# Performance work log

Hardware: AMD Instinct MI355X
Metric: run time of the kernel (lower is better)

## Reference

```python
import math
import jax
import jax.numpy as jnp
from jax import lax

D_MODEL = 1024
BATCH = 8
SEQ = 4096
DEPTH = 4

MEM_LEN = 256
MAX_POS_OFFSET = 4096

DN_HEADS = 4
DN_HEAD_DIM = 128
DN_KEY_DIM = DN_HEADS * DN_HEAD_DIM
DN_QKV_DIM = 3 * DN_KEY_DIM
DN_CONV = 4
DN_CHUNK = 64

SW_HEADS = 8
SW_HEAD_DIM = 64
SW_DIM = SW_HEADS * SW_HEAD_DIM
SW_BRANCHES = ((128, 1), (512, 4), (2048, 16))
SW_BLOCK = 128
ROPE_THETA = 10000.0

IN_SPLITS = (DN_QKV_DIM, DN_KEY_DIM, DN_HEADS, DN_HEADS, SW_DIM, SW_DIM, SW_DIM)
HYB_IN = sum(IN_SPLITS)
HYB_MIX = DN_KEY_DIM + SW_DIM

S5_GROUP = 16
S5_GROUPS = D_MODEL // S5_GROUP
S5_STATE = 64

X_HEADS = 4
X_HEAD_DIM = D_MODEL // X_HEADS

FFN_HIDDEN = -(-8 * D_MODEL // (3 * 256)) * 256

N_EVEN = (DEPTH + 1) // 2
N_ODD = DEPTH // 2
DEEPNORM_ALPHA = (2 * DEPTH) ** 0.25
DEEPNORM_BETA = (8 * DEPTH) ** -0.25
LN_EPS = 1e-5
RMS_EPS = 1e-6


def _split_points(sizes):
    pts, acc = [], 0
    for s in sizes[:-1]:
        acc += s
        pts.append(acc)
    return pts


def layer_norm(x, g, b):
    xf = x.astype(jnp.float32)
    mu = xf.mean(-1, keepdims=True)
    var = jnp.square(xf - mu).mean(-1, keepdims=True)
    return (xf - mu) * lax.rsqrt(var + LN_EPS) * g.astype(jnp.float32) + b.astype(jnp.float32)


def post_norm(h, sub, g, b):
    return layer_norm(DEEPNORM_ALPHA * h.astype(jnp.float32) + sub.astype(jnp.float32), g, b).astype(h.dtype)


def rms_norm(x, g):
    xf = x.astype(jnp.float32)
    return xf * lax.rsqrt(jnp.mean(xf * xf, -1, keepdims=True) + RMS_EPS) * g.astype(jnp.float32)


def l2_normalize(x):
    xf = x.astype(jnp.float32)
    return xf * lax.rsqrt(jnp.sum(xf * xf, -1, keepdims=True) + RMS_EPS)


def causal_depthwise_conv(x, w):
    k, c = w.shape
    return lax.conv_general_dilated(
        x, w.astype(x.dtype)[:, None, :], window_strides=(1,), padding=[(k - 1, 0)],
        dimension_numbers=('NWC', 'WIO', 'NWC'), feature_group_count=c)


def rope(x, pos):
    d = x.shape[-1]
    inv_freq = ROPE_THETA ** (-jnp.arange(0, d, 2, dtype=jnp.float32) / d)
    ang = pos.astype(jnp.float32)[..., None] * inv_freq
    cos, sin = jnp.cos(ang)[:, :, None, :], jnp.sin(ang)[:, :, None, :]
    xf = x.astype(jnp.float32)
    x1, x2 = xf[..., : d // 2], xf[..., d // 2:]
    return jnp.concatenate([x1 * cos - x2 * sin, x2 * cos + x1 * sin], -1).astype(x.dtype)


def gated_delta_rule(q, k, v, g, beta):
    bsz, s, h, dk = q.shape
    dv = v.shape[-1]
    c = DN_CHUNK
    n = s // c

    def chunk(t):
        return t.reshape(bsz, n, c, h, -1).transpose(0, 3, 1, 2, 4)

    q = chunk(q) * (dk ** -0.5)
    k = chunk(k)
    v = chunk(v)
    g = jnp.cumsum(chunk(g[..., None])[..., 0], axis=-1)
    beta = chunk(beta[..., None])[..., 0]
    causal = jnp.tril(jnp.ones((c, c), dtype=bool))
    strict = jnp.tril(jnp.ones((c, c), dtype=bool), -1)
    decay = jnp.exp(jnp.where(causal, g[..., :, None] - g[..., None, :], -jnp.inf))
    k_beta = k * beta[..., None]
    lower = jnp.where(strict, jnp.einsum('bhnid,bhnjd->bhnij', k_beta, k), 0.0) * decay
    eye = jnp.eye(c, dtype=jnp.float32)
    rhs = jnp.concatenate([v * beta[..., None], k_beta * jnp.exp(g)[..., None]], axis=-1)
    sol = lax.linalg.triangular_solve(lower + eye, rhs, left_side=True, lower=True,
                                      unit_diagonal=True)
    u, w = sol[..., :dv], sol[..., dv:]
    intra = jnp.einsum('bhnid,bhnjd->bhnij', q, k) * decay
    q_dec = q * jnp.exp(g)[..., None]
    g_last = g[..., -1]
    k_dec = k * jnp.exp(g_last[..., None] - g)[..., None]

    def step(state, inp):
        q_c, w_c, u_c, k_c, a_c, gl = inp
        v_new = u_c - jnp.einsum('bhcd,bhde->bhce', w_c, state)
        out = (jnp.einsum('bhcd,bhde->bhce', q_c, state)
               + jnp.einsum('bhij,bhje->bhie', a_c, v_new))
        state = state * jnp.exp(gl)[..., None, None] + jnp.einsum('bhcd,bhce->bhde', k_c, v_new)
        return state, out

    xs = tuple(jnp.moveaxis(t, 2, 0) for t in (q_dec, w, u, k_dec, intra, g_last))
    state0 = jnp.zeros((bsz, h, dk, dv), jnp.float32)
    _, out = lax.scan(step, state0, xs)
    return out.transpose(1, 0, 3, 2, 4).reshape(bsz, s, h, dv)


def gated_deltanet(qkv, z, b_logit, a_logit, conv_w, a_log, dt_bias, norm_g):
    bsz, s, _ = qkv.shape
    qkv = jax.nn.silu(causal_depthwise_conv(qkv, conv_w))
    q, k, v = jnp.split(qkv, [DN_KEY_DIM, 2 * DN_KEY_DIM], axis=-1)
    heads = lambda t: t.reshape(bsz, s, DN_HEADS, DN_HEAD_DIM)
    q = l2_normalize(heads(q))
    k = l2_normalize(heads(k))
    v = heads(v).astype(jnp.float32)
    beta = jax.nn.sigmoid(b_logit.astype(jnp.float32))
    g = -jnp.exp(a_log.astype(jnp.float32)) * jax.nn.softplus(
        a_logit.astype(jnp.float32) + dt_bias.astype(jnp.float32))
    o = gated_delta_rule(q, k, v, g, beta)
    o = rms_norm(o, norm_g) * jax.nn.silu(heads(z).astype(jnp.float32))
    return o.reshape(bsz, s, DN_KEY_DIM)


def dilated_branch(q, k, v, window, dilation):
    bsz, s, h, d = q.shape
    steps = window // dilation
    span = dilation * SW_BLOCK
    s_pad = -(-s // span) * span
    length = s_pad // dilation
    nb = length // SW_BLOCK

    def to_blocks(t):
        t = jnp.pad(t, ((0, 0), (0, s_pad - s), (0, 0), (0, 0)))
        t = t.reshape(bsz, length, dilation, h, -1).transpose(0, 2, 1, 3, 4)
        return t.reshape(bsz, dilation, nb, SW_BLOCK, h, -1)

    def with_prev(t):
        prev = jnp.pad(t, ((0, 0), (0, 0), (1, 0), (0, 0), (0, 0), (0, 0)))[:, :, :-1]
        return jnp.concatenate([prev, t], axis=3)

    def from_blocks(t):
        t = t.reshape(bsz, dilation, length, h, -1).transpose(0, 2, 1, 3, 4)
        return t.reshape(bsz, s_pad, h, -1)[:, :s]

    qb = to_blocks(q)
    kw = with_prev(to_blocks(k))
    vw = with_prev(to_blocks(v))
    scores = jnp.einsum('brnqhd,brnkhd->brnhqk', qb, kw,
                        preferred_element_type=jnp.float32) * (d ** -0.5)
    qi = jnp.arange(SW_BLOCK)[:, None] + SW_BLOCK
    kj = jnp.arange(2 * SW_BLOCK)[None, :]
    dist = qi - kj
    blk = jnp.arange(nb)[:, None, None]
    valid = (dist >= 0) & (dist <= steps) & (blk * SW_BLOCK + kj - SW_BLOCK >= 0)
    scores = jnp.where(valid[None, None, :, None], scores, -jnp.inf)
    m = scores.max(-1, keepdims=True)
    p = jnp.exp(scores - m)
    l = p.sum(-1)
    o = jnp.einsum('brnhqk,brnkhd->brnqhd', p, vw.astype(jnp.float32))
    o = o / jnp.swapaxes(l, -1, -2)[..., None]
    lse = jnp.swapaxes(m[..., 0] + jnp.log(l), -1, -2)
    return from_blocks(o), from_blocks(lse[..., None])[..., 0]


def dilated_attention(q, k, v, pos):
    q = rope(q, pos)
    k = rope(k, pos)
    outs, lses = [], []
    for window, dilation in SW_BRANCHES:
        o, lse = dilated_branch(q, k, v, window, dilation)
        outs.append(o)
        lses.append(lse)
    wts = jax.nn.softmax(jnp.stack(lses), axis=0)[..., None]
    return jnp.sum(jnp.stack(outs) * wts, axis=0)


def delta_dilated_mixer(h, positions, w_in, conv_w, a_log, dt_bias, norm_g, w_out):
    bsz, s, _ = h.shape
    proj = h @ w_in
    dn_qkv, dn_z, dn_b, dn_a, sw_q, sw_k, sw_v = jnp.split(proj, _split_points(IN_SPLITS), axis=-1)
    a_out = gated_deltanet(dn_qkv, dn_z, dn_b, dn_a, conv_w, a_log, dt_bias, norm_g)
    heads = lambda t: t.reshape(bsz, s, SW_HEADS, SW_HEAD_DIM)
    b_out = dilated_attention(heads(sw_q), heads(sw_k), heads(sw_v), positions).reshape(bsz, s, SW_DIM)
    mixed = jnp.concatenate([a_out, b_out], axis=-1).astype(h.dtype)
    return mixed @ w_out


def _lin_rec_combine(e1, e2):
    a1, b1 = e1
    a2, b2 = e2
    return a1 * a2, a2 * b1 + b2


def s5_mixer(u, a_re, a_im, log_dt, b_re, b_im, c_re, c_im, d_skip, w_o, w_g):
    bsz, s, d = u.shape
    uf = u.astype(jnp.float32)
    ug = uf.reshape(bsz, s, S5_GROUPS, S5_GROUP)
    f32 = jnp.float32
    a = lax.complex(a_re.astype(f32), a_im.astype(f32))
    dt = jnp.exp(log_dt.astype(f32))[:, None]
    a_bar = jnp.exp(a * dt)
    b_bar = ((a_bar - 1.0) / a)[..., None] * lax.complex(b_re.astype(f32), b_im.astype(f32))
    bu = jnp.einsum('gph,bsgh->bsgp', b_bar, ug.astype(jnp.complex64))
    a_seq = jnp.broadcast_to(a_bar, (1, s) + a_bar.shape)
    _, states = lax.associative_scan(_lin_rec_combine, (a_seq, bu), axis=1)
    y = (jnp.einsum('ghp,bsgp->bsgh', c_re.astype(f32), states.real)
         - jnp.einsum('ghp,bsgp->bsgh', c_im.astype(f32), states.imag))
    y = y.reshape(bsz, s, d) + d_skip.astype(f32) * uf
    hid = jax.nn.gelu(y).astype(u.dtype)
    return (hid @ w_o) * jax.nn.sigmoid(hid @ w_g)


def memory_cross_attention(h, mem, wq, wk, wv, wo):
    bsz, s, _ = h.shape
    m = mem.shape[1]
    q = (h @ wq).reshape(bsz, s, X_HEADS, X_HEAD_DIM)
    k = (mem @ wk).reshape(bsz, m, X_HEADS, X_HEAD_DIM)
    v = (mem @ wv).reshape(bsz, m, X_HEADS, X_HEAD_DIM)
    scores = jnp.einsum('bqhd,bkhd->bhqk', q, k, preferred_element_type=jnp.float32) * (X_HEAD_DIM ** -0.5)
    p = jax.nn.softmax(scores, axis=-1)
    o = jnp.einsum('bhqk,bkhd->bqhd', p, v.astype(jnp.float32)).reshape(bsz, s, D_MODEL)
    return o.astype(h.dtype) @ wo


def swiglu(h, wg, wu, wd):
    return (jax.nn.silu(h @ wg) * (h @ wu)) @ wd


def setup_inputs(seed: int = 0) -> dict:
    key = jax.random.key(seed)
    keys = iter(jax.random.split(key, 48))
    f32 = jnp.float32

    def nrm(shape, scale):
        return jax.random.normal(next(keys), shape, f32) * scale

    def uni(shape, lo, hi):
        return jax.random.uniform(next(keys), shape, f32, lo, hi)

    def gain(shape):
        return 1.0 + nrm(shape, 0.02)
# ... rest of the reference not shown
```

## Files before the change

### kernel.hip

```cpp
#include <hip/hip_runtime.h>
#include <hip/hip_cooperative_groups.h>
#include <cstdio>
namespace cg = cooperative_groups;
#ifndef USE_XATTN_MFMA
#define USE_XATTN_MFMA 1
#endif
#ifndef USE_S5_GEMM
#define USE_S5_GEMM 1
#endif
#ifndef USE_DIL_MFMA
#define USE_DIL_MFMA 1
#endif

typedef unsigned short bf16_t;
using bf16x8 = __attribute__((ext_vector_type(8))) short;
using f32x4 = __attribute__((ext_vector_type(4))) float;
#define DI __device__ __forceinline__

constexpr int T_ = 32768, S_ = 4096;
constexpr size_t MiB = (size_t)1 << 20;
constexpr size_t SZ_SQ = (size_t)1024 * 1024, SZ_WIN = (size_t)3712 * 1024, SZ_GLU = (size_t)2048 * 1024,
                 SZ_GU = (size_t)5632 * 1024, SZ_WD = (size_t)1024 * 2816;
constexpr size_t SZ_COMMON = 4 * SZ_SQ + SZ_GU + SZ_WD;
constexpr size_t W_EVEN0 = 4 * SZ_COMMON;
constexpr size_t W_ODD0 = W_EVEN0 + 2 * (SZ_WIN + SZ_SQ);
constexpr float ALPHA = 1.681792830507429f;

constexpr size_t OFF_W = 0;
constexpr size_t OFF_ROPE = 125 * MiB;
constexpr size_t OFF_HB = 133 * MiB;
constexpr size_t OFF_KX = 197 * MiB;
constexpr size_t OFF_VX = 201 * MiB;
constexpr size_t OFF_BIG = 205 * MiB;
constexpr size_t OFF_BAR = 511 * MiB;
constexpr size_t OFF_DNQKV = OFF_BIG;
constexpr size_t OFF_Z = OFF_BIG + 96 * MiB;
constexpr size_t OFF_SWQ = OFF_BIG + 128 * MiB;
constexpr size_t OFF_SWK = OFF_BIG + 160 * MiB;
constexpr size_t OFF_SWV = OFF_BIG + 192 * MiB;
constexpr size_t OFF_LOGIT = OFF_BIG + 224 * MiB;
constexpr size_t OFF_QD = OFF_BIG + 225 * MiB;
constexpr size_t OFF_KD = OFF_BIG + 257 * MiB;
constexpr size_t OFF_INTRA = OFF_BIG + 289 * MiB;
constexpr size_t OFF_WB = OFF_HB;
constexpr size_t OFF_UB = OFF_HB + 32 * MiB;
constexpr size_t OFF_EG = OFF_KX;
constexpr size_t OFF_XQ = OFF_BIG;
constexpr size_t OFF_XO = OFF_BIG + 64 * MiB;
constexpr size_t OFF_ACT = OFF_BIG;
constexpr size_t OFF_HID = OFF_BIG;
constexpr size_t OFF_SIN = OFF_BIG + 64 * MiB;
constexpr size_t OFF_KTAB = OFF_BIG + 80 * MiB;
constexpr size_t OFF_ETAB = OFF_BIG + 82 * MiB;
constexpr size_t OFF_GTAB = OFF_BIG + 90 * MiB;
constexpr size_t OFF_AL = OFF_BIG + 98 * MiB;

struct Params {
  const float* x; const float* mem; const int* pos;
  const float* hyb_w_in; const float* dn_conv_w; const float* dn_a_log; const float* dn_dt_bias; const float* dn_norm_g; const float* hyb_w_out;
  const float* s5_a_re; const float* s5_a_im; const float* s5_log_dt; const float* s5_b_re; const float* s5_b_im; const float* s5_c_re; const float* s5_c_im;
  const float* s5_d; const float* s5_glu_wo; const float* s5_glu_wg;
  const float* ln_mix_g; const float* ln_mix_b;
  const float* xq_w; const float* xk_w; const float* xv_w; const float* xo_w; const float* ln_x_g; const float* ln_x_b;
  const float* ffn_wg; const float* ffn_wu; const float* ffn_wd; const float* ln_ffn_g; const float* ln_ffn_b;
  float* out; char* ws;
};

DI int TID() { int t = threadIdx.x; asm volatile("" : "+v"(t)); return t; }
DI int BID() { int t = blockIdx.x; asm volatile("" : "+s"(t)); return t; }
DI int GDIM() { int t = gridDim.x; asm volatile("" : "+s"(t)); return t; }
DI bf16_t f2bf(float x) { unsigned u = __float_as_uint(x); u += 0x7fffu + ((u >> 16) & 1u); return (bf16_t)(u >> 16); }
DI float bf2f(bf16_t v) { return __uint_as_float(((unsigned)v) << 16); }
DI unsigned pack2(float a, float b) { return (unsigned)f2bf(a) | ((unsigned)f2bf(b) << 16); }
using u32x4 = __attribute__((ext_vector_type(4))) unsigned;
using u32x2 = __attribute__((ext_vector_type(2))) unsigned;
DI bf16x8 pack8(f32x4 a, f32x4 b) {
  u32x4 t; t[0] = pack2(a[0], a[1]); t[1] = pack2(a[2], a[3]); t[2] = pack2(b[0], b[1]); t[3] = pack2(b[2], b[3]);
  return __builtin_bit_cast(bf16x8, t);
}
#define MFMA16(a, b, c) __builtin_amdgcn_mfma_f32_16x16x32_bf16((a), (b), (c), 0, 0, 0)
DI int kperm(int x) { return (x & ~31) | (((x >> 2) & 3) * 8 + ((x >> 4) & 1) * 4 + (x & 3)); }
DI float wave_sum(float v) { for (int o = 32; o > 0; o >>= 1) v += __shfl_xor(v, o); return v; }
DI float wave_max(float v) { for (int o = 32; o > 0; o >>= 1) v = fmaxf(v, __shfl_xor(v, o)); return v; }
DI float sigmoidf_(float x) { return 1.f / (1.f + __expf(-x)); }
DI float siluf_(float x) { return x * sigmoidf_(x); }
DI float softplusf_(float x) { return fmaxf(x, 0.f) + log1pf(__expf(-fabsf(x))); }
DI float gelu_tanh(float x) { float u = 0.7978845608028654f * (x + 0.044715f * x * x * x); return 0.5f * x * (1.f + tanhf(u)); }

template <class CM>
DI void transpose_job(bf16_t* dst, int Ndst, int K, int srcStride, CM colptr, float* tile) {
  const int ntk = K / 64, ntiles = (Ndst / 64) * ntk;
  const int tid = TID();
  for (int tl = BID(); tl < ntiles; tl += GDIM()) {
    const int r0 = (tl / ntk) * 64, k0 = (tl % ntk) * 64;
    const int q4 = tid & 15, kl0 = tid >> 4;
    const float* cp = colptr(r0 + 4 * q4);
    float4 v[4];
#pragma unroll
    for (int i = 0; i < 4; ++i) v[i] = cp ? *(const float4*)(cp + (size_t)(k0 + kl0 + 16 * i) * srcStride) : make_float4(0.f, 0.f, 0.f, 0.f);
#pragma unroll
    for (int i = 0; i < 4; ++i) {
      float* t = tile + (kl0 + 16 * i) * 65 + 4 * q4;
      t[0] = v[i].x; t[1] = v[i].y; t[2] = v[i].z; t[3] = v[i].w;
    }
    __syncthreads();
#pragma unroll
    for (int i = 0; i < 2; ++i) {
      const int c = tid + 256 * i, rr = c >> 3, kc = (c & 7) * 8;
      const float* t = tile + kc * 65 + rr;
      uint4 o;
      o.x = pack2(t[0], t[65]); o.y = pack2(t[2 * 65], t[3 * 65]); o.z = pack2(t[4 * 65], t[5 * 65]); o.w = pack2(t[6 * 65], t[7 * 65]);
      *(uint4*)(dst + (size_t)(r0 + rr) * K + k0 + kc) = o;
    }
    __syncthreads();
  }
}

DI void phase_prologue(const Params& p, float* smem) {
  bf16_t* W = (bf16_t*)(p.ws + OFF_W);
  for (int l = 0; l < 4; ++l) {
    bf16_t* wc = W + (size_t)l * SZ_COMMON;
    const float* s;
    s = p.xq_w + (size_t)l * SZ_SQ; transpose_job(wc, 1024, 1024, 1024, [=](int r) { return s + r; }, smem);
    s = p.xk_w + (size_t)l * SZ_SQ; transpose_job(wc + SZ_SQ, 1024, 1024, 1024, [=](int r) { return s + r; }, smem);
    s = p.xv_w + (size_t)l * SZ_SQ; transpose_job(wc + 2 * SZ_SQ, 1024, 1024, 1024, [=](int r) { return s + r; }, smem);
    s = p.xo_w + (size_t)l * SZ_SQ; transpose_job(wc + 3 * SZ_SQ, 1024, 1024, 1024, [=](int r) { return s + r; }, smem);
    {
      const float* g = p.ffn_wg + (size_t)l * 1024 * 2816; const float* u = p.ffn_wu + (size_t)l * 1024 * 2816;
      transpose_job(wc + 4 * SZ_SQ, 5632, 1024, 2816, [=](int r) { int c = (r >> 5) * 16 + (r & 15); return ((r >> 4) & 1) ? (u + c) : (g + c); }, smem);
    }
    s = p.ffn_wd + (size_t)l * 2816 * 1024; transpose_job(wc + 4 * SZ_SQ + SZ_GU, 1024, 2816, 1024, [=](int r) { return s + r; }, smem);
  }
  for (int i = 0; i < 2; ++i) {
    bf16_t* we = W + W_EVEN0 + (size_t)i * (SZ_WIN + SZ_SQ);
    const float* s = p.hyb_w_in + (size_t)i * 1024 * 3592;
    transpose_job(we, 3712, 1024, 3592, [=](int r) -> const float* {
      if (r < 2048) return s + r;
      if (r < 3584) return s + r + 8;
      if (r < 3592) return s + 2048 + (r - 3584);
      return nullptr; }, smem);
    const float* s2 = p.hyb_w_out + (size_t)i * SZ_SQ;
    transpose_job(we + SZ_WIN, 1024, 1024, 1024, [=](int r) { return s2 + r; }, smem);
    bf16_t* wo = W + W_ODD0 + (size_t)i * SZ_GLU;
    const float* a = p.s5_glu_wo + (size_t)i * SZ_SQ; const float* b = p.s5_glu_wg + (size_t)i * SZ_SQ;
    transpose_job(wo, 2048, 1024, 1024, [=](int r) { int c = (r >> 5) * 16 + (r & 15); return ((r >> 4) & 1) ? (b + c) : (a + c); }, smem);
  }
  const size_t gtid = (size_t)BID() * 256 + TID(), gsz = (size_t)GDIM() * 256;
  bf16_t* hb = (bf16_t*)(p.ws + OFF_HB);
  for (size_t i = gtid; i < (size_t)T_ * 256; i += gsz) {
    float4 v = ((const float4*)p.x)[i];
    ((float4*)p.out)[i] = v;
    uint2 o; o.x = pack2(v.x, v.y); o.y = pack2(v.z, v.w);
    ((uint2*)hb)[i] = o;
  }
  float* rc = (float*)(p.ws + OFF_ROPE); float* rs = rc + (size_t)T_ * 32;
  for (size_t i = gtid; i < (size_t)T_ * 32; i += gsz) {
    int t = (int)(i >> 5), j = (int)(i & 31);
    float invf = (float)exp(-(double)(2 * j) / 64.0 * 9.210340371976184);
    float ang = (float)p.pos[t] * invf;
    double a = (double)ang;
    double k = rint(a * 0.15915494309189535);
    float r = (float)(a - k * 6.283185307179586);
    rc[i] = cosf(r); rs[i] = sinf(r);
  }
}

constexpr int LDT = 72;
template <class AL, class BL, class EP>
DI void gemm_tile(int m0, int n0, int nks, AL aload, BL bload, EP epi, bf16_t* smem) {
  bf16_t* As = smem; bf16_t* Bs = smem + 2 * 128 * LDT;
  const int tid = TID(), lane = tid & 63, wave = tid >> 6;
  const int wm = wave >> 1, wn = wave & 1, l15 = lane & 15, quad = lane >> 4;
  const int lrow = tid >> 3, lkc = (tid & 7) * 8;
  f32x4 acc[4][4];
#pragma unroll
  for (int i = 0; i < 4; ++i)
#pragma unroll
    for (int j = 0; j < 4; ++j) acc[i][j] = f32x4{0.f, 0.f, 0.f, 0.f};
  uint4 ra0[4], rb0[4], ra1[4], rb1[4];
#pragma unroll
  for (int i = 0; i < 4; ++i) { ra0[i] = aload(m0 + lrow + 32 * i, 0, lkc); rb0[i] = bload(n0 + lrow + 32 * i, 0, lkc); }
#pragma unroll
  for (int i = 0; i < 4; ++i) { ra1[i] = aload(m0 + lrow + 32 * i, 1, lkc); rb1[i] = bload(n0 + lrow + 32 * i, 1, lkc); }
#pragma unroll
  for (int i = 0; i < 4; ++i) {
    *(uint4*)(As + (lrow + 32 * i) * LDT + lkc) = ra0[i];
    *(uint4*)(Bs + (lrow + 32 * i) * LDT + lkc) = rb0[i];
  }
  __syncthreads();
  auto compute = [&](int cur) {
    const bf16_t* Ab = As + cur * 128 * LDT; const bf16_t* Bb = Bs + cur * 128 * LDT;
#pragma unroll
    for (int kk = 0; kk < 2; ++kk) {
      bf16x8 a[4], b[4];
#pragma unroll
      for (int mt = 0; mt < 4; ++mt) a[mt] = *(const bf16x8*)(Ab + (wm * 64 + mt * 16 + l15) * LDT + kk * 32 + quad * 8);
#pragma unroll
      for (int nt = 0; nt < 4; ++nt) b[nt] = *(const bf16x8*)(Bb + (wn * 64 + nt * 16 + l15) * LDT + kk * 32 + quad * 8);
#pragma unroll
      for (int mt = 0; mt < 4; ++mt)
#pragma unroll
        for (int nt = 0; nt < 4; ++nt) acc[mt][nt] = __builtin_amdgcn_mfma_f32_16x16x32_bf16(b[nt], a[mt], acc[mt][nt], 0, 0, 0);
    }
  };
  for (int ks = 0; ks < nks; ks += 2) {
    if (ks + 2 < nks) {
#pragma unroll
      for (int i = 0; i < 4; ++i) { ra0[i] = aload(m0 + lrow + 32 * i, ks + 2, lkc); rb0[i] = bload(n0 + lrow + 32 * i, ks + 2, lkc); }
    }
    compute(0);
#pragma unroll
    for (int i = 0; i < 4; ++i) {
      *(uint4*)(As + 128 * LDT + (lrow + 32 * i) * LDT + lkc) = ra1[i];
      *(uint4*)(Bs + 128 * LDT + (lrow + 32 * i) * LDT + lkc) = rb1[i];
    }
    __syncthreads();
    if (ks + 3 < nks) {
#pragma unroll
      for (int i = 0; i < 4; ++i) { ra1[i] = aload(m0 + lrow + 32 * i, ks + 3, lkc); rb1[i] = bload(n0 + lrow + 32 * i, ks + 3, lkc); }
    }
    compute(1);
    if (ks + 2 < nks) {
#pragma unroll
      for (int i = 0; i < 4; ++i) {
        *(uint4*)(As + (lrow + 32 * i) * LDT + lkc) = ra0[i];
        *(uint4*)(Bs + (lrow + 32 * i) * LDT + lkc) = rb0[i];
      }
    }
    __syncthreads();
  }
  epi(acc, m0 + wm * 64, n0 + wn * 64);
}

DI void tile_of(int w, int mtiles, int ntiles, int xcd, int& m0, int& n0) {
  const int mper = mtiles >> 3, full = mper * 8;
  int gidx = w / full;
  const int ngroups = (ntiles + 7) >> 3;
  if (gidx > ngroups - 1) gidx = ngroups - 1;
  const int rest = w - gidx * full;
  const int wg = min(8, ntiles - 8 * gidx);
  const int ml = rest / wg, ni = 8 * gidx + (rest - ml * wg);
  m0 = (ml * 8 + xcd) * 128; n0 = ni * 128;
}
template <class AL, class BL, class EP>
DI void gemm_stream(int mtiles, int ntiles, int nks, AL aload, BL bload, EP epi, bf16_t* smem) {
  const int xcd = BID() & 7, slot = BID() >> 3, nslot = GDIM() >> 3;
  const int per = (mtiles >> 3) * ntiles;
  if (slot >= per) return;
  bf16_t* As = smem; bf16_t* Bs = smem + 2 * 128 * LDT;
  const int tid = TID(), lane = tid & 63, wave = tid >> 6;
  const int wm = wave >> 1, wc = wave & 1, l15 = lane & 15, quad = lane >> 4;
  const int lrow = tid >> 3, lkc = (tid & 7) * 8;
  f32x4 acc[4][4];
  uint4 ra0[4], rb0[4], ra1[4], rb1[4];
  int w = slot;
  int m0, n0;
  tile_of(w, mtiles, ntiles, xcd, m0, n0);
#pragma unroll
  for (int i = 0; i < 4; ++i) { ra0[i] = aload(m0 + lrow + 32 * i, 0, lkc); rb0[i] = bload(n0 + lrow + 32 * i, 0, lkc); }
#pragma unroll
  for (int i = 0; i < 4; ++i) { ra1[i] = aload(m0 + lrow + 32 * i, 1, lkc); rb1[i] = bload(n0 + lrow + 32 * i, 1, lkc); }
#pragma unroll
  for (int i = 0; i < 4; ++i) {
    *(uint4*)(As + (lrow + 32 * i) * LDT + lkc) = ra0[i];
    *(uint4*)(Bs + (lrow + 32 * i) * LDT + lkc) = rb0[i];
  }
  __syncthreads();
  auto compute = [&](int cur) {
    const bf16_t* Ab = As + cur * 128 * LDT; const bf16_t* Bb = Bs + cur * 128 * LDT;
#pragma unroll
    for (int kk = 0; kk < 2; ++kk) {
      bf16x8 a[4], b[4];
#pragma unroll
      for (int mt = 0; mt < 4; ++mt) a[mt] = *(const bf16x8*)(Ab + (wm * 64 + mt * 16 + l15) * LDT + kk * 32 + quad * 8);
#pragma unroll
      for (int nt = 0; nt < 4; ++nt) b[nt] = *(const bf16x8*)(Bb + (wc * 64 + nt * 16 + l15) * LDT + kk * 32 + quad * 8);
#pragma unroll
      for (int mt = 0; mt < 4; ++mt)
#pragma unroll
        for (int nt = 0; nt < 4; ++nt) acc[mt][nt] = __builtin_amdgcn_mfma_f32_16x16x32_bf16(b[nt], a[mt], acc[mt][nt], 0, 0, 0);
    }
  };
  for (;;) {
    const int wnext = w + nslot;
    const bool has_next = wnext < per;
    int m1 = 0, n1 = 0;
    if (has_next) tile_of(wnext, mtiles, ntiles, xcd, m1, n1);
#pragma unroll
    for (int i = 0; i < 4; ++i)
#pragma unroll
      for (int j = 0; j < 4; ++j) acc[i][j] = f32x4{0.f, 0.f, 0.f, 0.f};
    for (int ks = 0; ks < nks; ks += 2) {
      const bool in2 = ks + 2 < nks;
      if (in2 || has_next) {
        const int mm = in2 ? m0 : m1, nn = in2 ? n0 : n1, kq = in2 ? ks + 2 : 0;
#pragma unroll
        for (int i = 0; i < 4; ++i) { ra0[i] = aload(mm + lrow + 32 * i, kq, lkc); rb0[i] = bload(nn + lrow + 32 * i, kq, lkc); }
      }
      compute(0);
#pragma unroll
      for (int i = 0; i < 4; ++i) {
        *(uint4*)(As + 128 * LDT + (lrow + 32 * i) * LDT + lkc) = ra1[i];
        *(uint4*)(Bs + 128 * LDT + (lrow + 32 * i) * LDT + lkc) = rb1[i];
      }
      __syncthreads();
      if (in2 || has_next) {
        const int mm = in2 ? m0 : m1, nn = in2 ? n0 : n1, kq = in2 ? ks + 3 : 1;
#pragma unroll
        for (int i = 0; i < 4; ++i) { ra1[i] = aload(mm + lrow + 32 * i, kq, lkc); rb1[i] = bload(nn + lrow + 32 * i, kq, lkc); }
      }
      compute(1);
      if (in2 || has_next) {
#pragma unroll
        for (int i = 0; i < 4; ++i) {
          *(uint4*)(As + (lrow + 32 * i) * LDT + lkc) = ra0[i];
          *(uint4*)(Bs + (lrow + 32 * i) * LDT + lkc) = rb0[i];
        }
      }
      __syncthreads();
    }
    epi(acc, m0 + wm * 64, n0 + wc * 64);
    if (!has_next) break;
    w = wnext; m0 = m1; n0 = n1;
  }
}

template <class F>
DI void for_tiles(int mtiles, int ntiles, F f) {
  const int xcd = BID() & 7, slot = BID() >> 3, nslot = GDIM() >> 3;
  const int per = (mtiles >> 3) * ntiles;
  for (int w = slot; w < per; w += nslot) {
    int mi = w / ntiles, ni = w - mi * ntiles;
    f((mi * 8 + xcd), ni);
  }
}

#define EPI_LOOP for (int mt = 0; mt < 4; ++mt) for (int nt = 0; nt < 4; ++nt) for (int r = 0; r < 4; ++r)

DI void epi_resid(const Params& p, f32x4 (&acc)[4][4], int rb, int cb) {
  const int lane = TID() & 63, l15 = lane & 15, quad = lane >> 4;
#pragma unroll
  for (int mt = 0; mt < 4; ++mt)
#pragma unroll
    for (int nt = 0; nt < 4; ++nt) {
      float4* ptr = (float4*)(p.out + (size_t)(rb + mt * 16 + l15) * 1024 + cb + nt * 16 + quad * 4);
      float4 h = *ptr;
      h.x = ALPHA * h.x + acc[mt][nt][0]; h.y = ALPHA * h.y + acc[mt][nt][1]; h.z = ALPHA * h.z + acc[mt][nt][2]; h.w = ALPHA * h.w + acc[mt][nt][3];
      *ptr = h;
    }
}
DI void epi_bf16(bf16_t* dst, int ld, f32x4 (&acc)[4][4], int rb, int cb) {
  const int lane = TID() & 63, l15 = lane & 15, quad = lane >> 4;
#pragma unroll
  for (int mt = 0; mt < 4; ++mt)
#pragma unroll
    for (int nt = 0; nt < 4; ++nt) {
      u32x2 v; v[0] = pack2(acc[mt][nt][0], acc[mt][nt][1]); v[1] = pack2(acc[mt][nt][2], acc[mt][nt][3]);
      *(u32x2*)(dst + (size_t)(rb + mt * 16 + l15) * ld + cb + nt * 16 + quad * 4) = v;
    }
}

struct PlainLoad {
  const bf16_t* base; int ld;
  DI uint4 operator()(int row, int ks, int kc) const { return *(const uint4*)((const char*)base + (unsigned)((row * ld + ks * 64 + kc) * 2)); }
};

DI void phase_proj(const Params& p, int i, bf16_t* smem) {
  const bf16_t* W = (const bf16_t*)(p.ws + OFF_W) + W_EVEN0 + (size_t)i * (SZ_WIN + SZ_SQ);
  PlainLoad al{(const bf16_t*)(p.ws + OFF_HB), 1024}, bl{W, 1024};
  bf16_t* dnqkv = (bf16_t*)(p.ws + OFF_DNQKV); bf16_t* z = (bf16_t*)(p.ws + OFF_Z);
  bf16_t* swq = (bf16_t*)(p.ws + OFF_SWQ); bf16_t* swk = (bf16_t*)(p.ws + OFF_SWK); bf16_t* swv = (bf16_t*)(p.ws + OFF_SWV);
  float* logit = (float*)(p.ws + OFF_LOGIT);
  const float* rc = (const float*)(p.ws + OFF_ROPE); const float* rs = rc + (size_t)T_ * 32;
  {
    gemm_stream(256, 29, 16, al, bl, [&](f32x4 (&acc)[4][4], int rb, int cb) {
      const int lane = TID() & 63, l15 = lane & 15, quad = lane >> 4;
      if (cb < 1536) epi_bf16(dnqkv, 1536, acc, rb, cb);
      else if (cb < 2048) epi_bf16(z, 512, acc, rb, cb - 1536);
      else if (cb < 3072) {
        bf16_t* dst = (cb < 2560) ? swq : swk; const int c0 = (cb < 2560) ? cb - 2048 : cb - 2560;
#pragma unroll
        for (int mt = 0; mt < 4; ++mt) {
          const int row = rb + mt * 16 + l15;
#pragma unroll
          for (int nt = 0; nt < 2; ++nt) {
            const int d = nt * 16 + quad * 4;
            const float4 c = *(const float4*)(rc + (size_t)row * 32 + d), sn = *(const float4*)(rs + (size_t)row * 32 + d);
            const f32x4 x1 = acc[mt][nt], x2 = acc[mt][nt + 2];
            u32x2 o1, o2;
            o1[0] = pack2(x1[0] * c.x - x2[0] * sn.x, x1[1] * c.y - x2[1] * sn.y); o1[1] = pack2(x1[2] * c.z - x2[2] * sn.z, x1[3] * c.w - x2[3] * sn.w);
            o2[0] = pack2(x2[0] * c.x + x1[0] * sn.x, x2[1] * c.y + x1[1] * sn.y); o2[1] = pack2(x2[2] * c.z + x1[2] * sn.z, x2[3] * c.w + x1[3] * sn.w);
            *(u32x2*)(dst + (size_t)row * 512 + c0 + d) = o1;
            *(u32x2*)(dst + (size_t)row * 512 + c0 + d + 32) = o2;
          }
        }
      } else if (cb < 3584) epi_bf16(swv, 512, acc, rb, cb - 3072);
      else if (cb == 3584) {
        if (quad < 2) {
#pragma unroll
          for (int mt = 0; mt < 4; ++mt)
            *(float4*)(logit + (size_t)(rb + mt * 16 + l15) * 8 + quad * 4) = make_float4(acc[mt][0][0], acc[mt][0][1], acc[mt][0][2], acc[mt][0][3]);
        }
      }
    }, smem);
  }
}

DI void phase_dil_attn(const Params& p, int first, int nblk);

DI void phase_dn_prep(const Params& p, int i, char* smem) {
  bf16_t* qs = (bf16_t*)smem; bf16_t* ks = qs + 64 * 136; bf16_t* vs = ks + 64 * 136;
  float* Lm = (float*)(smem + 3 * 17408); float* beta = Lm + 64 * 68; float* gcum = beta + 64; float* egc = gcum + 64;
  const bf16_t* dnqkv = (const bf16_t*)(p.ws + OFF_DNQKV);
  const float* logit = (const float*)(p.ws + OFF_LOGIT);
  bf16_t* qd_g = (bf16_t*)(p.ws + OFF_QD); bf16_t* kd_g = (bf16_t*)(p.ws + OFF_KD); bf16_t* in_g = (bf16_t*)(p.ws + OFF_INTRA);
  bf16_t* w_g = (bf16_t*)(p.ws + OFF_WB); bf16_t* u_g = (bf16_t*)(p.ws + OFF_UB); float* eg_g = (float*)(p.ws + OFF_EG);
  const float* cw = p.dn_conv_w + (size_t)i * 4 * 1536;
  const int tid = TID(), wave = tid >> 6, lane = tid & 63, l15 = lane & 15, quad = lane >> 4;
  const float QS = 0.08838834764831845f;
  for (int item = BID(); item < 2048; item += GDIM()) {
    const int b = item >> 8, h = (item >> 6) & 3, n = item & 63;
    const int t0 = b * 4096 + n * 64, s0 = n * 64;
    const float A = __expf(p.dn_a_log[i * 4 + h]), dtb = p.dn_dt_bias[i * 4 + h];
    {
      float cw0[3][4], cw1[3][4], x0[3][4], x1[3][4];
#pragma unroll
      for (int which = 0; which < 3; ++which)
#pragma unroll
        for (int j = 0; j < 4; ++j) {
          const int col = which * 512 + h * 128 + lane * 2;
          cw0[which][j] = cw[j * 1536 + col]; cw1[which][j] = cw[j * 1536 + col + 1];
        }
      const int ilb = wave * 16;
#pragma unroll
      for (int which = 0; which < 3; ++which)
#pragma unroll
        for (int j = 0; j < 3; ++j) {
          const int sq = s0 + ilb - 3 + j;
          unsigned v = 0u;
          if (sq >= 0) v = *(const unsigned*)(dnqkv + (size_t)(t0 + ilb - 3 + j) * 1536 + which * 512 + h * 128 + lane * 2);
          x0[which][j + 1] = bf2f((bf16_t)(v & 0xffff)); x1[which][j + 1] = bf2f((bf16_t)(v >> 16));
        }
#pragma unroll 4
      for (int tt = 0; tt < 16; ++tt) {
        const int il = ilb + tt;
#pragma unroll
        for (int which = 0; which < 3; ++which) {
          x0[which][0] = x0[which][1]; x0[which][1] = x0[which][2]; x0[which][2] = x0[which][3];
          x1[which][0] = x1[which][1]; x1[which][1] = x1[which][2]; x1[which][2] = x1[which][3];
          const unsigned v = *(const unsigned*)(dnqkv + (size_t)(t0 + il) * 1536 + which * 512 + h * 128 + lane * 2);
          x0[which][3] = bf2f((bf16_t)(v & 0xffff)); x1[which][3] = bf2f((bf16_t)(v >> 16));
          float y0 = cw0[which][0] * x0[which][0] + cw0[which][1] * x0[which][1] + cw0[which][2] * x0[which][2] + cw0[which][3] * x0[which][3];
          float y1 = cw1[which][0] * x1[which][0] + cw1[which][1] * x1[which][1] + cw1[which][2] * x1[which][2] + cw1[which][3] * x1[which][3];
          y0 = siluf_(y0); y1 = siluf_(y1);
          if (which < 2) {
            float ss = wave_sum(y0 * y0 + y1 * y1);
            float sc = rsqrtf(ss + 1e-6f);
            y0 *= sc; y1 *= sc;
          }
          bf16_t* dst = (which == 0) ? qs : (which == 1 ? ks : vs);
          *(unsigned*)(dst + il * 136 + lane * 2) = pack2(y0, y1);
        }
      }
    }
    if (wave == 0) {
      const size_t row = (size_t)(t0 + lane);
      const float bl = logit[row * 8 + h], al = logit[row * 8 + 4 + h];
      float g = -A * softplusf_(al + dtb);
#pragma unroll
      for (int o = 1; o < 64; o <<= 1) { float v = __shfl_up(g, o); if (lane >= o) g += v; }
// ... 471 lines not shown
    });
  }
}


DI void phase_xattn(const Params& p, bf16_t* smem) {
  const int tid = TID(), wave = tid >> 6, lane = tid & 63, l15 = lane & 15, quad = lane >> 4;
  const bf16_t* q = (const bf16_t*)(p.ws + OFF_XQ); const bf16_t* kx = (const bf16_t*)(p.ws + OFF_KX); const bf16_t* vxT = (const bf16_t*)(p.ws + OFF_VX);
  bf16_t* xo = (bf16_t*)(p.ws + OFF_XO);
  uint4 rg0, rg1, rg2, rg3, rg4, rg5, rg6, rg7;
#define XA_KLOAD(c_) do { const bf16_t* s_ = kx + (size_t)(b * 256 + (c_) * 64 + (tid >> 5)) * 1024 + h * 256 + (tid & 31) * 8; \
    rg0 = *(const uint4*)(s_); rg1 = *(const uint4*)(s_ + 8 * 1024); rg2 = *(const uint4*)(s_ + 16 * 1024); rg3 = *(const uint4*)(s_ + 24 * 1024); \
    rg4 = *(const uint4*)(s_ + 32 * 1024); rg5 = *(const uint4*)(s_ + 40 * 1024); rg6 = *(const uint4*)(s_ + 48 * 1024); rg7 = *(const uint4*)(s_ + 56 * 1024); } while (0)
#define XA_KSTORE(buf_) do { bf16_t* d_ = (buf_) + (tid >> 5) * 264 + (tid & 31) * 8; \
    *(uint4*)(d_) = rg0; *(uint4*)(d_ + 8 * 264) = rg1; *(uint4*)(d_ + 16 * 264) = rg2; *(uint4*)(d_ + 24 * 264) = rg3; \
    *(uint4*)(d_ + 32 * 264) = rg4; *(uint4*)(d_ + 40 * 264) = rg5; *(uint4*)(d_ + 48 * 264) = rg6; *(uint4*)(d_ + 56 * 264) = rg7; } while (0)
#define XA_VLOAD(c_) do { const bf16_t* s_ = vxT + ((size_t)((b * 4 + h) * 256 + (tid >> 3))) * 256 + (c_) * 64 + (tid & 7) * 8; \
    rg0 = *(const uint4*)(s_); rg1 = *(const uint4*)(s_ + 32 * 256); rg2 = *(const uint4*)(s_ + 64 * 256); rg3 = *(const uint4*)(s_ + 96 * 256); \
    rg4 = *(const uint4*)(s_ + 128 * 256); rg5 = *(const uint4*)(s_ + 160 * 256); rg6 = *(const uint4*)(s_ + 192 * 256); rg7 = *(const uint4*)(s_ + 224 * 256); } while (0)
#define XA_VSTORE(buf_) do { bf16_t* d_ = (buf_) + (tid >> 3) * 72 + (tid & 7) * 8; \
    *(uint4*)(d_) = rg0; *(uint4*)(d_ + 32 * 72) = rg1; *(uint4*)(d_ + 64 * 72) = rg2; *(uint4*)(d_ + 96 * 72) = rg3; \
    *(uint4*)(d_ + 128 * 72) = rg4; *(uint4*)(d_ + 160 * 72) = rg5; *(uint4*)(d_ + 192 * 72) = rg6; *(uint4*)(d_ + 224 * 72) = rg7; } while (0)
  for (int item = BID(); item < 2048; item += GDIM()) {
    const int b = item >> 8, h = (item >> 6) & 3, qb = item & 63;
    const size_t tq = (size_t)b * 4096 + qb * 64 + wave * 16 + l15;
    XA_KLOAD(0);
    bf16x8 qf[8];
#pragma unroll
    for (int ks = 0; ks < 8; ++ks) qf[ks] = *(const bf16x8*)(q + tq * 1024 + h * 256 + ks * 32 + quad * 8);
    XA_KSTORE(smem);
    __syncthreads();
    f32x4 s[16];
#pragma unroll
    for (int c = 0; c < 4; ++c) {
      const bf16_t* cur = smem + (c & 1) * 18432; bf16_t* nxt = smem + ((c + 1) & 1) * 18432;
      if (c < 3) XA_KLOAD(c + 1); else XA_VLOAD(0);
#pragma unroll
      for (int m4 = 0; m4 < 4; ++m4) {
        f32x4 a = {0.f, 0.f, 0.f, 0.f};
#pragma unroll
        for (int ks = 0; ks < 8; ++ks) a = MFMA16(*(const bf16x8*)(cur + (m4 * 16 + l15) * 264 + ks * 32 + quad * 8), qf[ks], a);
        s[c * 4 + m4] = a;
      }
      if (c < 3) XA_KSTORE(nxt); else XA_VSTORE(nxt);
      __syncthreads();
    }
    float m = -1e30f;
#pragma unroll
    for (int mt = 0; mt < 16; ++mt)
#pragma unroll
      for (int r = 0; r < 4; ++r) m = fmaxf(m, s[mt][r]);
    m = fmaxf(m, __shfl_xor(m, 16)); m = fmaxf(m, __shfl_xor(m, 32));
    const float c1 = 0.0625f * 1.4426950408889634f;
    float l = 0.f;
#pragma unroll
    for (int mt = 0; mt < 16; ++mt)
#pragma unroll
      for (int r = 0; r < 4; ++r) { float pv = exp2f((s[mt][r] - m) * c1); s[mt][r] = pv; l += pv; }
    l += __shfl_xor(l, 16); l += __shfl_xor(l, 32);
    f32x4 o[16];
#pragma unroll
    for (int dt = 0; dt < 16; ++dt) o[dt] = f32x4{0.f, 0.f, 0.f, 0.f};
#pragma unroll
    for (int c = 0; c < 4; ++c) {
      const bf16_t* cur = smem + (c & 1) * 18432; bf16_t* nxt = smem + ((c + 1) & 1) * 18432;
      if (c < 3) XA_VLOAD(c + 1);
#pragma unroll
      for (int s2 = 0; s2 < 2; ++s2) {
        const bf16x8 pf = pack8(s[4 * c + 2 * s2], s[4 * c + 2 * s2 + 1]);
#pragma unroll
        for (int dt = 0; dt < 16; ++dt) o[dt] = MFMA16(*(const bf16x8*)(cur + (dt * 16 + l15) * 72 + s2 * 32 + quad * 8), pf, o[dt]);
      }
      if (c < 3) XA_VSTORE(nxt);
      __syncthreads();
    }
    const float il = 1.f / l;
#pragma unroll
    for (int dt = 0; dt < 16; ++dt) {
      u32x2 v; v[0] = pack2(o[dt][0] * il, o[dt][1] * il); v[1] = pack2(o[dt][2] * il, o[dt][3] * il);
      *(u32x2*)(xo + tq * 1024 + h * 256 + dt * 16 + quad * 4) = v;
    }
  }
}

template <int R, int NT>
DI void dil_branch(const bf16_t* swk, const bf16_t* swv, size_t rowbase, int h, int tok0, const bf16x8 (&qf)[2], float& m, float& l, f32x4 (&o)[4],
                   int l15, int quad) {
  constexpr int U = 16 / R, W = 128 * R;
  f32x4 s[NT];
#pragma unroll
  for (int kt = 0; kt < NT; ++kt) {
    int kap = tok0 - W + R * (kt * 16 + l15);
    kap = min(max(kap, 0), 4095);
    const bf16_t* kp = swk + (rowbase + kap) * 512 + h * 64 + quad * 8;
    f32x4 a = {0.f, 0.f, 0.f, 0.f};
    a = MFMA16(*(const bf16x8*)kp, qf[0], a);
    a = MFMA16(*(const bf16x8*)(kp + 32), qf[1], a);
    s[kt] = a;
    if ((kt & 3) == 3) __builtin_amdgcn_sched_barrier(0);
  }
  float mx = m;
  const float c1 = 0.125f * 1.4426950408889634f;
#pragma unroll
  for (int kt = 0; kt < NT; ++kt)
#pragma unroll
    for (int r2 = 0; r2 < 4; ++r2) {
      const int c = kt * 16 + quad * 4 + r2;
      const int dist = U * l15 + 128 - c;
      const int kap = tok0 - W + R * c;
      const bool ok = (dist >= 0) && (dist <= 128) && (kap >= 0);
      const float v = ok ? s[kt][r2] * c1 : -1e30f;
      s[kt][r2] = v; mx = fmaxf(mx, v);
    }
  mx = fmaxf(mx, __shfl_xor(mx, 16)); mx = fmaxf(mx, __shfl_xor(mx, 32));
  const float corr = exp2f(m - mx);
  m = mx; l *= corr;
#pragma unroll
  for (int dt = 0; dt < 4; ++dt) { o[dt][0] *= corr; o[dt][1] *= corr; o[dt][2] *= corr; o[dt][3] *= corr; }
#pragma unroll
  for (int kt = 0; kt < NT; ++kt)
#pragma unroll
    for (int r2 = 0; r2 < 4; ++r2) { float pv = exp2f(s[kt][r2] - mx); s[kt][r2] = pv; l += pv; }
  constexpr int NS = (NT + 1) / 2;
#pragma unroll
  for (int s2 = 0; s2 < NS; ++s2) {
    const f32x4 z4 = {0.f, 0.f, 0.f, 0.f};
    const bf16x8 pf = pack8(s[2 * s2], (2 * s2 + 1 < NT) ? s[(2 * s2 + 1 < NT) ? 2 * s2 + 1 : 0] : z4);
    u32x2 vv[8];
#pragma unroll
    for (int j = 0; j < 8; ++j) {
      const int c = (2 * s2 + (j >> 2)) * 16 + quad * 4 + (j & 3);
      int kap = tok0 - W + R * c;
      kap = min(max(kap, 0), 4095);
      vv[j] = *(const u32x2*)(swv + (rowbase + kap) * 512 + h * 64 + 4 * l15);
    }
#pragma unroll
    for (int t4 = 0; t4 < 4; ++t4) {
      u32x4 t;
#pragma unroll
      for (int m = 0; m < 4; ++m) {
        const unsigned a = vv[2 * m][t4 >> 1], b2 = vv[2 * m + 1][t4 >> 1];
        t[m] = (t4 & 1) ? ((a >> 16) | (b2 & 0xffff0000u)) : ((a & 0xffffu) | (b2 << 16));
      }
      o[t4] = MFMA16(__builtin_bit_cast(bf16x8, t), pf, o[t4]);
    }
    __builtin_amdgcn_sched_barrier(0);
  }
}

DI void phase_dil_attn(const Params& p, int first, int nblk) {
  const int wave = TID() >> 6, lane = TID() & 63, l15 = lane & 15, quad = lane >> 4;
  bf16_t* swq = (bf16_t*)(p.ws + OFF_SWQ); const bf16_t* swk = (const bf16_t*)(p.ws + OFF_SWK); const bf16_t* swv = (const bf16_t*)(p.ws + OFF_SWV);
  for (int item = first; item < 4096; item += nblk) {
    const int b = item >> 9, h = (item >> 6) & 7, G = (item >> 2) & 15, sub = item & 3;
    const int tok0 = G * 256 + sub * 4 + wave;
    const size_t rowbase = (size_t)b * 4096;
    const size_t tq = rowbase + tok0 + 16 * l15;
    bf16x8 qf[2];
    qf[0] = *(const bf16x8*)(swq + tq * 512 + h * 64 + quad * 8);
    qf[1] = *(const bf16x8*)(swq + tq * 512 + h * 64 + 32 + quad * 8);
    float m = -1e30f, l = 0.f;
    f32x4 o[4];
#pragma unroll
    for (int dt = 0; dt < 4; ++dt) o[dt] = f32x4{0.f, 0.f, 0.f, 0.f};
    dil_branch<16, 9>(swk, swv, rowbase, h, tok0, qf, m, l, o, l15, quad);
    dil_branch<4, 12>(swk, swv, rowbase, h, tok0, qf, m, l, o, l15, quad);
    dil_branch<1, 24>(swk, swv, rowbase, h, tok0, qf, m, l, o, l15, quad);
    l += __shfl_xor(l, 16); l += __shfl_xor(l, 32);
    const float il = 1.f / l;
    u32x4 w0, w1;
    w0[0] = pack2(o[0][0] * il, o[1][0] * il); w0[1] = pack2(o[2][0] * il, o[3][0] * il);
    w0[2] = pack2(o[0][1] * il, o[1][1] * il); w0[3] = pack2(o[2][1] * il, o[3][1] * il);
    w1[0] = pack2(o[0][2] * il, o[1][2] * il); w1[1] = pack2(o[2][2] * il, o[3][2] * il);
    w1[2] = pack2(o[0][3] * il, o[1][3] * il); w1[3] = pack2(o[2][3] * il, o[3][3] * il);
    *(u32x4*)(swq + tq * 512 + h * 64 + quad * 16) = w0;
    *(u32x4*)(swq + tq * 512 + h * 64 + quad * 16 + 8) = w1;
  }
}

DI void phase_xo(const Params& p, int l, bf16_t* smem) {
  const bf16_t* wc = (const bf16_t*)(p.ws + OFF_W) + (size_t)l * SZ_COMMON + 3 * SZ_SQ;
  PlainLoad al{(const bf16_t*)(p.ws + OFF_XO), 1024}, bl{wc, 1024};
  {
    gemm_stream(256, 8, 16, al, bl, [&](f32x4 (&acc)[4][4], int rb, int cb) { epi_resid(p, acc, rb, cb); }, smem);
  }
}

DI void phase_ffn_gu(const Params& p, int l, bf16_t* smem) {
  const bf16_t* W = (const bf16_t*)(p.ws + OFF_W) + (size_t)l * SZ_COMMON + 4 * SZ_SQ;
  PlainLoad al{(const bf16_t*)(p.ws + OFF_HB), 1024}, bl{W, 1024};
  bf16_t* act = (bf16_t*)(p.ws + OFF_ACT);
  {
    gemm_stream(256, 44, 16, al, bl, [&](f32x4 (&acc)[4][4], int rb, int cb) {
      const int lane = TID() & 63, l15 = lane & 15, quad = lane >> 4;
#pragma unroll
      for (int mt = 0; mt < 4; ++mt)
#pragma unroll
        for (int np = 0; np < 2; ++np) {
          u32x2 v;
          v[0] = pack2(siluf_(acc[mt][2 * np][0]) * acc[mt][2 * np + 1][0], siluf_(acc[mt][2 * np][1]) * acc[mt][2 * np + 1][1]);
          v[1] = pack2(siluf_(acc[mt][2 * np][2]) * acc[mt][2 * np + 1][2], siluf_(acc[mt][2 * np][3]) * acc[mt][2 * np + 1][3]);
          *(u32x2*)(act + (size_t)(rb + mt * 16 + l15) * 2816 + (cb >> 1) + np * 16 + quad * 4) = v;
        }
    }, smem);
  }
}
DI void phase_ffn_down(const Params& p, int l, bf16_t* smem) {
  const bf16_t* W = (const bf16_t*)(p.ws + OFF_W) + (size_t)l * SZ_COMMON + 4 * SZ_SQ + SZ_GU;
  PlainLoad al{(const bf16_t*)(p.ws + OFF_ACT), 2816}, bl{W, 2816};
  {
    gemm_stream(256, 8, 44, al, bl, [&](f32x4 (&acc)[4][4], int rb, int cb) { epi_resid(p, acc, rb, cb); }, smem);
  }
}


#define XB_TMO      128
#define XB_XCNT(j)  (256  + 64 * (j))
#define XB_XSUB(j)  (1280 + 64 * (j))
#define XB_XGEN(j)  (2304 + 64 * (j))
#define XB_TOP      3328
#define XB_TOPGEN   3392
#define XCD_BAR_WORDS 3456
#define XB_SPIN_CAP (1u << 22)
#define LAS __attribute__((address_space(3)))
DI unsigned xb_ld(unsigned* p) { return __hip_atomic_load(p, __ATOMIC_RELAXED, __HIP_MEMORY_SCOPE_AGENT); }
DI unsigned xb_add(unsigned* p, unsigned v) { return __hip_atomic_fetch_add(p, v, __ATOMIC_RELAXED, __HIP_MEMORY_SCOPE_AGENT); }
DI unsigned xb_xcc_id() { return (unsigned)__builtin_amdgcn_s_getreg((3 << 11) | 20) & 0xFu; }
#define XB_SPIN(cond, bar) do { unsigned _sp = 0; while (cond) { __builtin_amdgcn_s_sleep(1); \
    if ((++_sp & 255u) == 0u) { if (xb_ld(&(bar)[XB_TMO])) break; if (_sp > XB_SPIN_CAP) { atomicAdd(&(bar)[XB_TMO], 1u); break; } } } } while (0)
struct XcdBarrier { unsigned* bar; unsigned x; volatile LAS unsigned* st; };
DI XcdBarrier xcd_barrier_post(unsigned* bar, volatile LAS unsigned* st) {
  XcdBarrier b; b.bar = bar; b.x = xb_xcc_id(); b.st = st;
  if (threadIdx.x == 0) (void)xb_add(&bar[XB_XCNT(b.x)], 1u);
  return b;
}
DI void xcd_barrier_complete(unsigned* bar, unsigned x, unsigned& nloc, unsigned& nx) {
  const unsigned G = gridDim.x * gridDim.y * gridDim.z;
  unsigned sum, cnt, mine, sp = 0u;
  for (;;) {
    sum = 0u; cnt = 0u; mine = 0u;
#pragma unroll
    for (unsigned j = 0; j < 16; ++j) { const unsigned c = xb_ld(&bar[XB_XCNT(j)]); sum += c; cnt += (c > 0u) ? 1u : 0u; mine = (j == x) ? c : mine; }
    if (sum == G) break;
    __builtin_amdgcn_s_sleep(1);
    if ((++sp & 255u) == 0u) { if (xb_ld(&bar[XB_TMO])) break; if (sp > XB_SPIN_CAP) { atomicAdd(&bar[XB_TMO], 1u); break; } }
  }
  nloc = mine > 0u ? mine : 1u; nx = cnt > 0u ? cnt : 1u;
}
DI void xcd_barrier(const XcdBarrier& b) {
  asm volatile("s_waitcnt vmcnt(0)" ::: "memory");
  __syncthreads();
  if (threadIdx.x == 0) {
    unsigned* bar = b.bar;
    __builtin_amdgcn_s_waitcnt(0);
    unsigned nloc = b.st[0], nx = b.st[1];
    if (nloc == 0u) { xcd_barrier_complete(bar, b.x, nloc, nx); b.st[0] = nloc; b.st[1] = nx; }
    const unsigned old = xb_add(&bar[XB_XSUB(b.x)], 1u);
    const unsigned gen = old / nloc;
    if (old + 1u == (gen + 1u) * nloc) {
      __builtin_amdgcn_fence(__ATOMIC_RELEASE, "agent");
      asm volatile("s_waitcnt vmcnt(0)" ::: "memory");
      const unsigned og = xb_add(&bar[XB_TOP], 1u);
      const unsigned tg = og / nx;
      if (og + 1u == (tg + 1u) * nx) xb_add(&bar[XB_TOPGEN], 1u);
      else XB_SPIN(xb_ld(&bar[XB_TOPGEN]) == tg, bar);
      __builtin_amdgcn_fence(__ATOMIC_ACQUIRE, "agent");
      xb_add(&bar[XB_XGEN(b.x)], 1u);
      asm volatile("s_waitcnt vmcnt(0)" ::: "memory");
    } else {
      XB_SPIN(xb_ld(&bar[XB_XGEN(b.x)]) == gen, bar);
      __builtin_amdgcn_fence(__ATOMIC_ACQUIRE, "agent");
      asm volatile("s_waitcnt vmcnt(0)" ::: "memory");
    }
  }
  __syncthreads();
}

__global__ void __launch_bounds__(256, 2) fwd_megakernel(Params p) {
  cg::grid_group grid = cg::this_grid();
  __shared__ __attribute__((aligned(16))) char smem_raw[2 * 2 * 128 * LDT * 2];
  bf16_t* sm16 = (bf16_t*)smem_raw; float* sm32 = (float*)smem_raw;

  __shared__ uint4 xb_words;
  if (threadIdx.x == 0) xb_words = make_uint4(0u, 0u, 0u, 0u);
  __syncthreads();
  XcdBarrier xb = xcd_barrier_post((unsigned*)(p.ws + OFF_BAR), (volatile LAS unsigned*)&xb_words);
  phase_prologue(p, sm32);
  grid.sync();
  for (int l = 0; l < 4; ++l) {
    const int i = l >> 1;
    if ((l & 1) == 0) {
      phase_proj(p, i, sm16); xcd_barrier(xb);
      phase_dn_prep(p, i, smem_raw); xcd_barrier(xb);
      phase_mix(p, i, sm16); xcd_barrier(xb);
      phase_dn_post(p, i); xcd_barrier(xb);
      phase_wout(p, i, sm16); xcd_barrier(xb);
    } else {
#if USE_S5_GEMM
      phase_s5_tables(p, i, sm32); xcd_barrier(xb);
      phase_s5_end(p, sm16); xcd_barrier(xb);
      phase_s5_y(p, i, sm16); xcd_barrier(xb);
#else
      phase_s5_naive(p, i); xcd_barrier(xb);
#endif
      phase_glu(p, i, sm16); xcd_barrier(xb);
    }
    phase_ln(p, p.ln_mix_g + l * 1024, p.ln_mix_b + l * 1024); xcd_barrier(xb);
    phase_xproj(p, l, sm16); xcd_barrier(xb);
// ... 33 lines not shown
```

Measured before the change: 9.310 ms.

## Use hardware bf16 conversion, rcp sigmoid, branchless GEMM prefetch, remap dilated tokens

Float-to-bf16 rounding now uses the compiler's __bf16 conversion, vectorised for pairs, instead of manual integer rounding. Sigmoid uses the fast reciprocal builtin. The GEMM main loops drop the conditionals around the prefetch loads and LDS stores and load dummy k-slices on the last iteration, which keeps the loops branch-free at the cost of redundant loads. The dilated attention work-item mapping changes which tokens each block and wave handles, aiming for better locality. The manual rounding and the new conversion may differ on NaN and edge cases, and rcp is slightly less precise than a true divide.

```diff
diff --git a/kernel.hip b/kernel.hip
--- a/kernel.hip
+++ b/kernel.hip
@@ -69,9 +69,11 @@
 DI int TID() { int t = threadIdx.x; asm volatile("" : "+v"(t)); return t; }
 DI int BID() { int t = blockIdx.x; asm volatile("" : "+s"(t)); return t; }
 DI int GDIM() { int t = gridDim.x; asm volatile("" : "+s"(t)); return t; }
-DI bf16_t f2bf(float x) { unsigned u = __float_as_uint(x); u += 0x7fffu + ((u >> 16) & 1u); return (bf16_t)(u >> 16); }
+typedef float f32x2_t __attribute__((ext_vector_type(2)));
+typedef __bf16 bf16x2_t __attribute__((ext_vector_type(2)));
+DI bf16_t f2bf(float x) { return __builtin_bit_cast(bf16_t, (__bf16)x); }
 DI float bf2f(bf16_t v) { return __uint_as_float(((unsigned)v) << 16); }
-DI unsigned pack2(float a, float b) { return (unsigned)f2bf(a) | ((unsigned)f2bf(b) << 16); }
+DI unsigned pack2(float a, float b) { f32x2_t v = {a, b}; return __builtin_bit_cast(unsigned, __builtin_convertvector(v, bf16x2_t)); }
 using u32x4 = __attribute__((ext_vector_type(4))) unsigned;
 using u32x2 = __attribute__((ext_vector_type(2))) unsigned;
 DI bf16x8 pack8(f32x4 a, f32x4 b) {
@@ -82,7 +84,7 @@
 DI int kperm(int x) { return (x & ~31) | (((x >> 2) & 3) * 8 + ((x >> 4) & 1) * 4 + (x & 3)); }
 DI float wave_sum(float v) { for (int o = 32; o > 0; o >>= 1) v += __shfl_xor(v, o); return v; }
 DI float wave_max(float v) { for (int o = 32; o > 0; o >>= 1) v = fmaxf(v, __shfl_xor(v, o)); return v; }
-DI float sigmoidf_(float x) { return 1.f / (1.f + __expf(-x)); }
+DI float sigmoidf_(float x) { return __builtin_amdgcn_rcpf(1.f + __expf(-x)); }
 DI float siluf_(float x) { return x * sigmoidf_(x); }
 DI float softplusf_(float x) { return fmaxf(x, 0.f) + log1pf(__expf(-fabsf(x))); }
 DI float gelu_tanh(float x) { float u = 0.7978845608028654f * (x + 0.044715f * x * x * x); return 0.5f * x * (1.f + tanhf(u)); }
@@ -204,9 +206,10 @@
     }
   };
   for (int ks = 0; ks < nks; ks += 2) {
-    if (ks + 2 < nks) {
-#pragma unroll
-      for (int i = 0; i < 4; ++i) { ra0[i] = aload(m0 + lrow + 32 * i, ks + 2, lkc); rb0[i] = bload(n0 + lrow + 32 * i, ks + 2, lkc); }
+    {
+      const int kq = (ks + 2 < nks) ? ks + 2 : 0;
+#pragma unroll
+      for (int i = 0; i < 4; ++i) { ra0[i] = aload(m0 + lrow + 32 * i, kq, lkc); rb0[i] = bload(n0 + lrow + 32 * i, kq, lkc); }
     }
     compute(0);
 #pragma unroll
@@ -215,17 +218,16 @@
       *(uint4*)(Bs + 128 * LDT + (lrow + 32 * i) * LDT + lkc) = rb1[i];
     }
     __syncthreads();
-    if (ks + 3 < nks) {
-#pragma unroll
-      for (int i = 0; i < 4; ++i) { ra1[i] = aload(m0 + lrow + 32 * i, ks + 3, lkc); rb1[i] = bload(n0 + lrow + 32 * i, ks + 3, lkc); }
+    {
+      const int kq = (ks + 3 < nks) ? ks + 3 : 1;
+#pragma unroll
+      for (int i = 0; i < 4; ++i) { ra1[i] = aload(m0 + lrow + 32 * i, kq, lkc); rb1[i] = bload(n0 + lrow + 32 * i, kq, lkc); }
     }
     compute(1);
-    if (ks + 2 < nks) {
-#pragma unroll
-      for (int i = 0; i < 4; ++i) {
-        *(uint4*)(As + (lrow + 32 * i) * LDT + lkc) = ra0[i];
-        *(uint4*)(Bs + (lrow + 32 * i) * LDT + lkc) = rb0[i];
-      }
+#pragma unroll
+    for (int i = 0; i < 4; ++i) {
+      *(uint4*)(As + (lrow + 32 * i) * LDT + lkc) = ra0[i];
+      *(uint4*)(Bs + (lrow + 32 * i) * LDT + lkc) = rb0[i];
     }
     __syncthreads();
   }
@@ -284,7 +286,7 @@
   for (;;) {
     const int wnext = w + nslot;
     const bool has_next = wnext < per;
-    int m1 = 0, n1 = 0;
+    int m1 = m0, n1 = n0;
     if (has_next) tile_of(wnext, mtiles, ntiles, xcd, m1, n1);
 #pragma unroll
     for (int i = 0; i < 4; ++i)
@@ -292,7 +294,7 @@
       for (int j = 0; j < 4; ++j) acc[i][j] = f32x4{0.f, 0.f, 0.f, 0.f};
     for (int ks = 0; ks < nks; ks += 2) {
       const bool in2 = ks + 2 < nks;
-      if (in2 || has_next) {
+      {
         const int mm = in2 ? m0 : m1, nn = in2 ? n0 : n1, kq = in2 ? ks + 2 : 0;
 #pragma unroll
         for (int i = 0; i < 4; ++i) { ra0[i] = aload(mm + lrow + 32 * i, kq, lkc); rb0[i] = bload(nn + lrow + 32 * i, kq, lkc); }
@@ -304,18 +306,16 @@
         *(uint4*)(Bs + 128 * LDT + (lrow + 32 * i) * LDT + lkc) = rb1[i];
       }
       __syncthreads();
-      if (in2 || has_next) {
+      {
         const int mm = in2 ? m0 : m1, nn = in2 ? n0 : n1, kq = in2 ? ks + 3 : 1;
 #pragma unroll
         for (int i = 0; i < 4; ++i) { ra1[i] = aload(mm + lrow + 32 * i, kq, lkc); rb1[i] = bload(nn + lrow + 32 * i, kq, lkc); }
       }
       compute(1);
-      if (in2 || has_next) {
-#pragma unroll
-        for (int i = 0; i < 4; ++i) {
-          *(uint4*)(As + (lrow + 32 * i) * LDT + lkc) = ra0[i];
-          *(uint4*)(Bs + (lrow + 32 * i) * LDT + lkc) = rb0[i];
-        }
+#pragma unroll
+      for (int i = 0; i < 4; ++i) {
+        *(uint4*)(As + (lrow + 32 * i) * LDT + lkc) = ra0[i];
+        *(uint4*)(Bs + (lrow + 32 * i) * LDT + lkc) = rb0[i];
       }
       __syncthreads();
     }
@@ -1093,8 +1093,8 @@
   const int wave = TID() >> 6, lane = TID() & 63, l15 = lane & 15, quad = lane >> 4;
   bf16_t* swq = (bf16_t*)(p.ws + OFF_SWQ); const bf16_t* swk = (const bf16_t*)(p.ws + OFF_SWK); const bf16_t* swv = (const bf16_t*)(p.ws + OFF_SWV);
   for (int item = first; item < 4096; item += nblk) {
-    const int b = item >> 9, h = (item >> 6) & 7, G = (item >> 2) & 15, sub = item & 3;
-    const int tok0 = G * 256 + sub * 4 + wave;
+    const int b = item >> 9, h = (item >> 6) & 7, rho = (item >> 2) & 15, gq = item & 3;
+    const int tok0 = (gq * 4 + wave) * 256 + rho;
     const size_t rowbase = (size_t)b * 4096;
     const size_t tq = rowbase + tok0 + 16 * l15;
     bf16x8 qf[2];
```

Measured after the change: 8.958 ms. -3.8%, faster.
